# Optimization experiments

Hardware: AMD Instinct MI355X
Metric: run time of the kernel (lower is better)

The kernel has to match this reference:

```python
import jax, jax.numpy as jnp
from jax import lax
import numpy as np

D_MODEL = 1024
BATCH = 8
SEQ = 2048
DEPTH = 1

MEM_LEN = 256
HEAD_DIM = 64
NSA_HEADS = 16
NSA_KV_GROUPS = 4
NSA_HPG = NSA_HEADS // NSA_KV_GROUPS
CMP_LEN = 32
CMP_STRIDE = 16
CMP_HIDDEN = 256
SEL_BLOCK = 64
SEL_TOPK = 8
WINDOW = 512
Q_BLOCK = 128
ROPE_THETA = 500000.0
ROPE_DIM = HEAD_DIM // 4
RNN_WIDTH = D_MODEL
RNN_BLOCKS = 16
RNN_BLOCK_DIM = RNN_WIDTH // RNN_BLOCKS
CONV_WIDTH = 4
RGLRU_C = 8.0
XATTN_HEADS = 4
XATTN_WIDTH = XATTN_HEADS * HEAD_DIM
D_FF = 4 * D_MODEL
N_BRANCHES = 3
RMS_EPS = 1e-6

NSA_Q = NSA_HEADS * HEAD_DIM
NSA_KV = NSA_KV_GROUPS * HEAD_DIM
NSA_GATES = NSA_HEADS * 3
IN_WIDTHS = (NSA_Q, NSA_KV, NSA_KV, NSA_KV, NSA_KV, NSA_KV, NSA_KV, NSA_GATES,
             RNN_WIDTH, RNN_WIDTH, XATTN_WIDTH, N_BRANCHES * D_MODEL)
D_IN = sum(IN_WIDTHS)


def rms_norm(x, g):
    xf = x.astype(jnp.float32)
    y = xf * lax.rsqrt(jnp.mean(xf * xf, axis=-1, keepdims=True) + RMS_EPS)
    return (y * g.astype(jnp.float32)).astype(x.dtype)


def masked_softmax(s, mask):
    s = jnp.where(mask, s.astype(jnp.float32), -jnp.inf)
    m = jnp.max(s, axis=-1, keepdims=True)
    m = jnp.where(jnp.isfinite(m), m, 0.0)
    e = jnp.exp(s - m)
    return e / jnp.maximum(jnp.sum(e, axis=-1, keepdims=True), 1e-30)


def rope_tables(pos):
    inv = 1.0 / (ROPE_THETA ** (jnp.arange(0, ROPE_DIM, 2, dtype=jnp.float32) / ROPE_DIM))
    ang = pos.astype(jnp.float32)[:, None] * inv[None, :]
    return jnp.cos(ang), jnp.sin(ang)


def apply_partial_rope(x, cos, sin):
    half = ROPE_DIM // 2
    xf = x.astype(jnp.float32)
    x1 = xf[..., :half]
    x2 = xf[..., half:ROPE_DIM]
    out = jnp.concatenate([x1 * cos - x2 * sin, x2 * cos + x1 * sin, xf[..., ROPE_DIM:]], axis=-1)
    return out.astype(x.dtype)


def cmp_to_sel_weights(n_cmp, n_sel):
    c0 = np.arange(n_cmp)[:, None] * CMP_STRIDE
    s0 = np.arange(n_sel)[None, :] * SEL_BLOCK
    ov = np.clip(np.minimum(c0 + CMP_LEN, s0 + SEL_BLOCK) - np.maximum(c0, s0), 0, None)
    return (ov / CMP_LEN).astype(np.float32)


def compress_blocks(kv, pos_emb, w1, w2):
    B, G, S, hd = kv.shape
    n_cmp = (S - CMP_LEN) // CMP_STRIDE + 1
    idx = jnp.arange(n_cmp)[:, None] * CMP_STRIDE + jnp.arange(CMP_LEN)[None, :]
    blocks = kv[:, :, idx, :] + pos_emb
    flat = blocks.reshape(B, G, n_cmp, CMP_LEN * hd)
    return jax.nn.gelu(flat @ w1) @ w2


def nsa_mixer(q, k_c, v_c, k_s, v_s, k_w, v_w, gates):
    B, G, Hg, S, hd = q.shape
    n_cmp = k_c.shape[2]
    n_sel = S // SEL_BLOCK
    n_top = min(SEL_TOPK, n_sel)
    nq = S // Q_BLOCK
    scale = HEAD_DIM ** -0.5
    c2s = jnp.asarray(cmp_to_sel_weights(n_cmp, n_sel))
    cmp_end = jnp.arange(n_cmp) * CMP_STRIDE + (CMP_LEN - 1)
    ks_blocks = k_s.reshape(B, G, n_sel, SEL_BLOCK, hd)
    vs_blocks = v_s.reshape(B, G, n_sel, SEL_BLOCK, hd)
    kw_pad = jnp.pad(k_w, ((0, 0), (0, 0), (WINDOW, 0), (0, 0)))
    vw_pad = jnp.pad(v_w, ((0, 0), (0, 0), (WINDOW, 0), (0, 0)))
    bi = jnp.arange(B)[:, None, None, None]
    gi = jnp.arange(G)[None, :, None, None]
    blk_ids = jnp.arange(n_sel)

    def block(args):
        i, q_b, g_b = args
        t = i * Q_BLOCK + jnp.arange(Q_BLOCK)
        s_c = jnp.einsum('bghqd,bgnd->bghqn', q_b, k_c) * scale
        p_c = masked_softmax(s_c, cmp_end[None, :] <= t[:, None])
        o_c = jnp.einsum('bghqn,bgnd->bghqd', p_c.astype(q_b.dtype), v_c)
        imp = jnp.einsum('bghqn,ns->bgqs', p_c, c2s)
        cur = (t // SEL_BLOCK)[:, None]
        forced = (blk_ids == 0) | (blk_ids == cur) | (blk_ids == cur - 1)
        future = blk_ids * SEL_BLOCK > t[:, None]
        imp = jnp.where(forced, jnp.inf, jnp.where(future, -jnp.inf, imp))
        _, idx = lax.top_k(imp, n_top)
        k_g = ks_blocks[bi, gi, idx]
        v_g = vs_blocks[bi, gi, idx]
        key_pos = (idx[..., None] * SEL_BLOCK + jnp.arange(SEL_BLOCK)).reshape(B, G, 1, Q_BLOCK, n_top * SEL_BLOCK)
        s_s = jnp.einsum('bghqd,bgqkld->bghqkl', q_b, k_g).reshape(B, G, Hg, Q_BLOCK, n_top * SEL_BLOCK) * scale
        p_s = masked_softmax(s_s, key_pos <= t[:, None])
        o_s = jnp.einsum('bghqkl,bgqkld->bghqd',
                         p_s.astype(q_b.dtype).reshape(B, G, Hg, Q_BLOCK, n_top, SEL_BLOCK), v_g)
        start = i * Q_BLOCK
        k_b = lax.dynamic_slice_in_dim(kw_pad, start, Q_BLOCK + WINDOW, axis=2)
        v_b = lax.dynamic_slice_in_dim(vw_pad, start, Q_BLOCK + WINDOW, axis=2)
        w_pos = start - WINDOW + jnp.arange(Q_BLOCK + WINDOW)
        mask_w = (w_pos[None, :] <= t[:, None]) & (w_pos[None, :] > t[:, None] - WINDOW)
        s_w = jnp.einsum('bghqd,bgkd->bghqk', q_b, k_b) * scale
        p_w = masked_softmax(s_w, mask_w)
        o_w = jnp.einsum('bghqk,bgkd->bghqd', p_w.astype(q_b.dtype), v_b)
        return g_b[..., 0:1] * o_c + g_b[..., 1:2] * o_s + g_b[..., 2:3] * o_w

    q_blocks = jnp.moveaxis(q.reshape(B, G, Hg, nq, Q_BLOCK, hd), 3, 0)
    g_blocks = jnp.moveaxis(gates.reshape(B, G, Hg, nq, Q_BLOCK, 3), 3, 0)
    out = lax.map(block, (jnp.arange(nq), q_blocks, g_blocks))
    out = jnp.moveaxis(out, 0, 3).reshape(B, G, Hg, S, hd)
    return out.transpose(0, 3, 1, 2, 4).reshape(B, S, G * Hg * hd)


def causal_depthwise_conv(x, w, b):
    S = x.shape[1]
    xp = jnp.pad(x, ((0, 0), (CONV_WIDTH - 1, 0), (0, 0)))
    y = b
    for k in range(CONV_WIDTH):
        y = y + xp[:, k:k + S, :] * w[k]
    return y


def rg_lru(xr, w_a, b_a, w_i, b_i, lam):
    B, S, C = xr.shape
    xb = xr.reshape(B, S, RNN_BLOCKS, RNN_BLOCK_DIM)
    r = jax.nn.sigmoid(jnp.einsum('bsnk,nkj->bsnj', xb, w_a).reshape(B, S, C) + b_a)
    gi = jax.nn.sigmoid(jnp.einsum('bsnk,nkj->bsnj', xb, w_i).reshape(B, S, C) + b_i)
    log_a = -RGLRU_C * r.astype(jnp.float32) * jax.nn.softplus(-lam.astype(jnp.float32))
    a = jnp.exp(log_a)
    mult = jnp.sqrt(-jnp.expm1(2.0 * log_a))
    u = mult * (gi * xr).astype(jnp.float32)

    def combine(c1, c2):
        a1, b1 = c1
        a2, b2 = c2
        return a1 * a2, a2 * b1 + b2

    _, h = lax.associative_scan(combine, (a, u), axis=1)
    return h.astype(xr.dtype)


def cross_attention(q_x, mem, g_mem, w_mem_kv, w_xo):
    B, S, _ = q_x.shape
    M = mem.shape[1]
    q = q_x.reshape(B, S, XATTN_HEADS, HEAD_DIM)
    kv = (rms_norm(mem, g_mem) @ w_mem_kv).reshape(B, M, 2, XATTN_HEADS, HEAD_DIM)
    s = jnp.einsum('bshd,bmhd->bhsm', q, kv[:, :, 0]) * (HEAD_DIM ** -0.5)
    p = jax.nn.softmax(s.astype(jnp.float32), axis=-1).astype(q.dtype)
    o = jnp.einsum('bhsm,bmhd->bshd', p, kv[:, :, 1]).reshape(B, S, XATTN_WIDTH)
    return o @ w_xo


def setup_inputs(seed: int = 0) -> dict:
    key = jax.random.key(seed)
    ks = jax.random.split(key, 32)
    L = DEPTH

    def nrm(k, shape, fan_in):
        return jax.random.normal(k, shape, jnp.float32) * (fan_in ** -0.5)

    def gain(k, shape):
        return 1.0 + 0.02 * jax.random.normal(k, shape, jnp.float32)

    def small(k, shape):
        return 0.02 * jax.random.normal(k, shape, jnp.float32)

    u = jax.random.uniform(ks[20], (L, RNN_WIDTH), jnp.float32, 0.9, 0.999) ** (1.0 / RGLRU_C)
    rg_lambda = jnp.log(u) - jnp.log1p(-u)
    return {
        "x": jax.random.normal(ks[0], (BATCH, SEQ, D_MODEL), jnp.float32),
        "mem": jax.random.normal(ks[1], (BATCH, MEM_LEN, D_MODEL), jnp.float32),
        "g_mix": gain(ks[2], (L, D_MODEL)),
        "w_in": nrm(ks[3], (L, D_MODEL, D_IN), D_MODEL),
        "cmp_pos_k": small(ks[4], (L, CMP_LEN, HEAD_DIM)),
        "cmp_pos_v": small(ks[5], (L, CMP_LEN, HEAD_DIM)),
        "w_cmp_k1": nrm(ks[6], (L, CMP_LEN * HEAD_DIM, CMP_HIDDEN), CMP_LEN * HEAD_DIM),
        "w_cmp_k2": nrm(ks[7], (L, CMP_HIDDEN, HEAD_DIM), CMP_HIDDEN),
        "w_cmp_v1": nrm(ks[8], (L, CMP_LEN * HEAD_DIM, CMP_HIDDEN), CMP_LEN * HEAD_DIM),
        "w_cmp_v2": nrm(ks[9], (L, CMP_HIDDEN, HEAD_DIM), CMP_HIDDEN),
        "conv_w": nrm(ks[10], (L, CONV_WIDTH, RNN_WIDTH), CONV_WIDTH),
        "conv_b": small(ks[11], (L, RNN_WIDTH)),
        "w_rg_a": nrm(ks[12], (L, RNN_BLOCKS, RNN_BLOCK_DIM, RNN_BLOCK_DIM), RNN_BLOCK_DIM),
        "b_rg_a": small(ks[13], (L, RNN_WIDTH)),
        "w_rg_i": nrm(ks[14], (L, RNN_BLOCKS, RNN_BLOCK_DIM, RNN_BLOCK_DIM), RNN_BLOCK_DIM),
        "b_rg_i": small(ks[15], (L, RNN_WIDTH)),
        "rg_lambda": rg_lambda,
        "g_mem": gain(ks[16], (L, D_MODEL)),
        "w_mem_kv": nrm(ks[17], (L, D_MODEL, 2 * XATTN_WIDTH), D_MODEL),
        "w_xo": nrm(ks[18], (L, XATTN_WIDTH, D_MODEL), XATTN_WIDTH),
        "w_o": nrm(ks[19], (L, D_MODEL, D_MODEL), D_MODEL),
        "g_mlp": gain(ks[21], (L, D_MODEL)),
        "w_up": nrm(ks[22], (L, D_MODEL, D_FF), D_MODEL),
        "w_down": nrm(ks[23], (L, D_FF, D_MODEL), D_FF),
        "g_final": gain(ks[24], (D_MODEL,)),
    }


def reference(x, mem, g_mix, w_in, cmp_pos_k, cmp_pos_v, w_cmp_k1, w_cmp_k2, w_cmp_v1, w_cmp_v2,
              conv_w, conv_b, w_rg_a, b_rg_a, w_rg_i, b_rg_i, rg_lambda, g_mem, w_mem_kv, w_xo,
              w_o, g_mlp, w_up, w_down, g_final):
    B, S, D = x.shape
    G, Hg, hd = NSA_KV_GROUPS, NSA_HPG, HEAD_DIM
    offsets = np.cumsum(IN_WIDTHS)[:-1].tolist()
    cos, sin = rope_tables(jnp.arange(S))
    n_cmp = (S - CMP_LEN) // CMP_STRIDE + 1
    cos_c, sin_c = rope_tables(jnp.arange(n_cmp) * CMP_STRIDE + (CMP_LEN - 1))

    def to_groups(t):
        return t.reshape(B, S, G, hd).transpose(0, 2, 1, 3)

    h = x
    for l in range(DEPTH):
        u = rms_norm(h, g_mix[l])
        z = u @ w_in[l]
        (q_n, kc_raw, vc_raw, k_s, v_s, k_w, v_w, nsa_g,
         x_rnn, g_rnn, q_x, merge_g) = jnp.split(z, offsets, axis=-1)

        q = q_n.reshape(B, S, G, Hg, hd).transpose(0, 2, 3, 1, 4)
        q = apply_partial_rope(q, cos, sin)
        k_s = apply_partial_rope(to_groups(k_s), cos, sin)
        k_w = apply_partial_rope(to_groups(k_w), cos, sin)
        k_c = compress_blocks(to_groups(kc_raw), cmp_pos_k[l], w_cmp_k1[l], w_cmp_k2[l])
        k_c = apply_partial_rope(k_c, cos_c, sin_c)
        v_c = compress_blocks(to_groups(vc_raw), cmp_pos_v[l], w_cmp_v1[l], w_cmp_v2[l])
# ... rest of the reference not shown
```

## Files before the change

kernel.hip:

```cpp
#include <hip/hip_runtime.h>
#include <hip/hip_cooperative_groups.h>
#include <cstdint>
#include <cstdio>
namespace cg = cooperative_groups;

#ifndef MULTI
#define MULTI 0
#endif

typedef unsigned short bf16_t;
typedef short bf16x8 __attribute__((ext_vector_type(8)));
typedef float f32x4 __attribute__((ext_vector_type(4)));
typedef __bf16 bfv2 __attribute__((ext_vector_type(2)));
typedef float f32x2 __attribute__((ext_vector_type(2)));
typedef unsigned u32x4 __attribute__((ext_vector_type(4)));
typedef unsigned u32x2 __attribute__((ext_vector_type(2)));
#define DEV __device__ __forceinline__
DEV int opaque_tid() { int t = threadIdx.x; asm volatile("" : "+v"(t)); return t; }
#define MFMA16(a, b, c) __builtin_amdgcn_mfma_f32_16x16x32_bf16((a), (b), (c), 0, 0, 0)

constexpr int T = 16384, S = 2048;
constexpr int ZW = 4480;
constexpr int C_Q = 0, C_KC = 1024, C_VC = 1280, C_KS = 1536, C_KW = 1792, C_XR = 2048, C_GR = 3072, C_QX = 4096, C_G = 4352;
constexpr int NCMP = 127;
// ... 466 lines not shown
            const float xcv = sXf[(16 * w + 4 * fq + j) * 17 + fr];
            const float rg = sigm(R[j] + ba), gi = sigm(I[j] + bi);
            const float la = rg * cl;
            const float a_ = __expf(la);
            const float mult = sqrtf(fmaxf(1.f - a_ * a_, 0.f));
            const float u = mult * gi * xcv;
            h = a_ * h + u; pcum *= a_;
            hl[j] = h; pc[j] = pcum;
        }
        float A = pcum, H = h;
        float A1 = __shfl_up(A, 16), H1 = __shfl_up(H, 16);
        if (fq >= 1) { H = A * H1 + H; A = A * A1; }
        float A2 = __shfl_up(A, 32), H2 = __shfl_up(H, 32);
        if (fq >= 2) { H = A * H2 + H; A = A * A2; }
        float Ax = __shfl_up(A, 16), Hx = __shfl_up(H, 16);
        const float Ae = fq == 0 ? 1.f : Ax, He = fq == 0 ? 0.f : Hx;
        if (fq == 3) { sSum[w * 16 + fr] = A; sSum[64 + w * 16 + fr] = H; }
        __syncthreads();
        if (chunk + 2 < 32) {
            const u32x4* xp = (const u32x4*)(xbase + (size_t)(tc + 128 + lt) * ZW); xm0 = xp[0]; xm1 = xp[1];
            if (tid < 12) { const u32x4* hp = (const u32x4*)(xbase + (size_t)(tc + 125 + lt) * ZW); xh0 = hp[0]; xh1 = hp[1]; }
        }
        float cin = carry, mycin = 0.f;
#pragma unroll
        for (int ww = 0; ww < 4; ++ww) {
            if (ww == w) mycin = cin;
            cin = sSum[ww * 16 + fr] * cin + sSum[64 + ww * 16 + fr];
        }
        carry = cin;
        const float sq = Ae * mycin + He;
#pragma unroll
        for (int j = 0; j < 4; ++j) {
            const float hfin = hl[j] + pc[j] * sq;
            const size_t grow = (size_t)(b * S + tc + 16 * w + 4 * fq + j);
            bf16_t* op = dry ? ((bf16_t*)(P.ws + W_YX) + grow * 1024 + n * 64 + 16 * ct + fr) : (ZA + grow * ZW + C_GR + n * 64 + 16 * ct + fr);
            *op = f2bf(gelu_t(bf2f(gv[j])) * hfin);
        }
    }
}

constexpr float EXPC = 0.125f * 1.4426950408889634f;
struct AttnAcc { f32x4 o[4][2]; float m[2], l[2]; };
DEV void attn_init(AttnAcc& a) {
#pragma unroll
    for (int d = 0; d < 4; ++d)
#pragma unroll
        for (int q = 0; q < 2; ++q) a.o[d][q] = (f32x4){0.f, 0.f, 0.f, 0.f};
    a.m[0] = a.m[1] = -INFINITY; a.l[0] = a.l[1] = 0.f;
}
DEV bf16x8 mk8(unsigned a, unsigned b, unsigned c, unsigned d) { u32x4 u = {a, b, c, d}; return __builtin_bit_cast(bf16x8, u); }

template <class MF>
DEV void attn_step(const bf16_t* sK, const bf16_t* sVt, int vstride, const bf16x8 (&qf)[2][2], AttnAcc& st, const MF& mf, int fr, int fq) {
    f32x4 s[4][2];
#pragma unroll
    for (int kt = 0; kt < 4; ++kt) {
        s[kt][0] = (f32x4){0.f, 0.f, 0.f, 0.f}; s[kt][1] = (f32x4){0.f, 0.f, 0.f, 0.f};
#pragma unroll
        for (int ks = 0; ks < 2; ++ks) {
            const bf16x8 kf = *(const bf16x8*)(sK + (16 * kt + fr) * 80 + 32 * ks + 8 * fq);
            s[kt][0] = MFMA16(kf, qf[0][ks], s[kt][0]);
            s[kt][1] = MFMA16(kf, qf[1][ks], s[kt][1]);
        }
    }
#pragma unroll
    for (int qt = 0; qt < 2; ++qt) {
        float mx = -INFINITY;
#pragma unroll
        for (int kt = 0; kt < 4; ++kt)
#pragma unroll
            for (int j = 0; j < 4; ++j) {
                const float v = mf(qt, 16 * kt + 4 * fq + j) ? s[kt][qt][j] : -INFINITY;
                s[kt][qt][j] = v; mx = fmaxf(mx, v);
            }
        mx = fmaxf(mx, __shfl_xor(mx, 16)); mx = fmaxf(mx, __shfl_xor(mx, 32));
        const float mn = fmaxf(st.m[qt], mx);
        float alpha = 1.f, msub = 0.f;
        if (mn != -INFINITY) { alpha = __builtin_amdgcn_exp2f((st.m[qt] - mn) * EXPC); msub = mn; }
        st.m[qt] = mn;
        float ps = 0.f;
#pragma unroll
        for (int kt = 0; kt < 4; ++kt)
#pragma unroll
            for (int j = 0; j < 4; ++j) { const float p = __builtin_amdgcn_exp2f((s[kt][qt][j] - msub) * EXPC); s[kt][qt][j] = p; ps += p; }
        st.l[qt] = st.l[qt] * alpha + ps;
#pragma unroll
        for (int dt = 0; dt < 4; ++dt) st.o[dt][qt] *= alpha;
    }
#pragma unroll
    for (int ks = 0; ks < 2; ++ks) {
        bf16x8 pf[2];
#pragma unroll
        for (int qt = 0; qt < 2; ++qt)
            pf[qt] = mk8(pk2(s[2 * ks][qt][0], s[2 * ks][qt][1]), pk2(s[2 * ks][qt][2], s[2 * ks][qt][3]),
                         pk2(s[2 * ks + 1][qt][0], s[2 * ks + 1][qt][1]), pk2(s[2 * ks + 1][qt][2], s[2 * ks + 1][qt][3]));
#pragma unroll
        for (int dt = 0; dt < 4; ++dt) {
            const u32x2 v0 = *(const u32x2*)(sVt + (16 * dt + fr) * vstride + 32 * ks + 4 * fq);
            const u32x2 v1 = *(const u32x2*)(sVt + (16 * dt + fr) * vstride + 32 * ks + 16 + 4 * fq);
            const bf16x8 vf = mk8(v0.x, v0.y, v1.x, v1.y);
            st.o[dt][0] = MFMA16(vf, pf[0], st.o[dt][0]);
            st.o[dt][1] = MFMA16(vf, pf[1], st.o[dt][1]);
        }
    }
}
DEV void attn_step_fast(const bf16_t* sK, const bf16_t* sVt, const bf16x8 (&qf)[2][2], AttnAcc& st, const float (&bitoff)[2], int fr, int fq) {
    f32x4 s[4][2];
#pragma unroll
    for (int kt = 0; kt < 4; ++kt) {
        s[kt][0] = (f32x4){0.f, 0.f, 0.f, 0.f}; s[kt][1] = (f32x4){0.f, 0.f, 0.f, 0.f};
#pragma unroll
        for (int ks = 0; ks < 2; ++ks) {
            const bf16x8 kf = *(const bf16x8*)(sK + (16 * kt + fr) * 80 + 32 * ks + 8 * fq);
            s[kt][0] = MFMA16(kf, qf[0][ks], s[kt][0]);
            s[kt][1] = MFMA16(kf, qf[1][ks], s[kt][1]);
        }
    }
#pragma unroll
    for (int qt = 0; qt < 2; ++qt) {
        float mx = fmaxf(fmaxf(s[0][qt][0], s[0][qt][1]), fmaxf(s[0][qt][2], s[0][qt][3]));
#pragma unroll
        for (int kt = 1; kt < 4; ++kt) mx = fmaxf(mx, fmaxf(fmaxf(s[kt][qt][0], s[kt][qt][1]), fmaxf(s[kt][qt][2], s[kt][qt][3])));
        mx = fmaxf(mx, __shfl_xor(mx, 16)); mx = fmaxf(mx, __shfl_xor(mx, 32));
        const float mn = fmaxf(st.m[qt], mx);
        const float alpha = __builtin_amdgcn_exp2f((st.m[qt] - mn) * EXPC);
        st.m[qt] = mn;
        const float off = bitoff[qt] - mn * EXPC;
        float ps = 0.f;
#pragma unroll
        for (int kt = 0; kt < 4; ++kt)
#pragma unroll
            for (int j = 0; j < 4; ++j) { const float p = __builtin_amdgcn_exp2f(fmaf(s[kt][qt][j], EXPC, off)); s[kt][qt][j] = p; ps += p; }
        st.l[qt] = st.l[qt] * alpha + ps;
#pragma unroll
        for (int dt = 0; dt < 4; ++dt) st.o[dt][qt] *= alpha;
    }
#pragma unroll
    for (int ks = 0; ks < 2; ++ks) {
        bf16x8 pf[2];
#pragma unroll
        for (int qt = 0; qt < 2; ++qt)
            pf[qt] = mk8(pk2(s[2 * ks][qt][0], s[2 * ks][qt][1]), pk2(s[2 * ks][qt][2], s[2 * ks][qt][3]),
                         pk2(s[2 * ks + 1][qt][0], s[2 * ks + 1][qt][1]), pk2(s[2 * ks + 1][qt][2], s[2 * ks + 1][qt][3]));
#pragma unroll
        for (int dt = 0; dt < 4; ++dt) {
            const u32x2 v0 = *(const u32x2*)(sVt + (16 * dt + fr) * 72 + 32 * ks + 4 * fq);
            const u32x2 v1 = *(const u32x2*)(sVt + (16 * dt + fr) * 72 + 32 * ks + 16 + 4 * fq);
            const bf16x8 vf = mk8(v0.x, v0.y, v1.x, v1.y);
            st.o[dt][0] = MFMA16(vf, pf[0], st.o[dt][0]);
            st.o[dt][1] = MFMA16(vf, pf[1], st.o[dt][1]);
        }
    }
}
DEV void attn_fold_out(bf16_t* const (&op)[2], const AttnAcc& st, const float (&gate)[2]) {
#pragma unroll
    for (int qt = 0; qt < 2; ++qt) {
        float l = st.l[qt];
        l += __shfl_xor(l, 16); l += __shfl_xor(l, 32);
        const float sc = gate[qt] * __builtin_amdgcn_rcpf(fmaxf(l, 1e-30f));
#pragma unroll
        for (int dt = 0; dt < 4; ++dt) {
            const uint2 pv = *(const uint2*)(op[qt] + 16 * dt);
            f32x4 r = st.o[dt][qt] * sc;
            r[0] += lo_f(pv.x); r[1] += hi_f(pv.x); r[2] += lo_f(pv.y); r[3] += hi_f(pv.y);
            *(uint2*)(op[qt] + 16 * dt) = make_uint2(pk2(r[0], r[1]), pk2(r[2], r[3]));
        }
    }
}
DEV void attn_fold(f32x4 (&tot)[4][2], const AttnAcc& st, const float (&gate)[2]) {
#pragma unroll
    for (int qt = 0; qt < 2; ++qt) {
        float l = st.l[qt];
        l += __shfl_xor(l, 16); l += __shfl_xor(l, 32);
        const float sc = gate[qt] * __builtin_amdgcn_rcpf(fmaxf(l, 1e-30f));
#pragma unroll
        for (int dt = 0; dt < 4; ++dt) tot[dt][qt] += st.o[dt][qt] * sc;
    }
}
DEV void ld64(u32x4 (&r)[2], const bf16_t* src, size_t sstride, int tid) {
#pragma unroll
    for (int i = 0; i < 2; ++i) { const int c = tid + 256 * i; r[i] = *(const u32x4*)(src + (size_t)(c >> 3) * sstride + (c & 7) * 8); }
}
DEV void st64(bf16_t* dst, const u32x4 (&r)[2], int tid, int stride) {
#pragma unroll
    for (int i = 0; i < 2; ++i) { const int c = tid + 256 * i; *(u32x4*)(dst + (c >> 3) * stride + (c & 7) * 8) = r[i]; }
}

#define OUTP(QT) ((dry ? (bf16_t*)(P.ws + W_YX) + (size_t)(b * S + tq[QT]) * 1024 : ZA + (size_t)(b * S + tq[QT]) * ZW + C_Q) + head * 64 + 4 * fq)
#define LOAD_GATE(G2, BR) float G2[2]; { G2[0] = bf2f(ZA[(size_t)(b * S + tq[0]) * ZW + C_G + head * 3 + (BR)]); G2[1] = bf2f(ZA[(size_t)(b * S + tq[1]) * ZW + C_G + head * 3 + (BR)]); }
struct MaskAll { DEV bool operator()(int, int) const { return true; } };
struct MaskSel { unsigned bit[2]; int t[2]; int k0; DEV bool operator()(int qt, int kk) const { return bit[qt] && (k0 + kk <= t[qt]); } };
struct MaskWin { int t[2]; int k0; DEV bool operator()(int qt, int kk) const { const int k = k0 + kk; return k <= t[qt] && k > t[qt] - 512; } };

DEV void xattn_job(const Params& P, int job, char* smem, bool dry) {
    char* aux = (char*)P.out;
    bf16_t* ZA = (bf16_t*)(P.ws + W_ZA);
    const int qb = job & 15, h = (job >> 4) & 3, b = job >> 6;
    bf16_t* sK = (bf16_t*)smem;
    bf16_t* sVt = sK + 64 * 80;
    const int tid = opaque_tid(), w = tid >> 6, lane = tid & 63, fr = lane & 15, fq = lane >> 4;
    const int t0 = qb * 128 + w * 32;
    bf16x8 qf[2][2];
#pragma unroll
    for (int qt = 0; qt < 2; ++qt)
#pragma unroll
        for (int ks = 0; ks < 2; ++ks) qf[qt][ks] = *(const bf16x8*)(ZA + (size_t)(b * S + t0 + 16 * qt + fr) * ZW + C_QX + h * 64 + 32 * ks + 8 * fq);
    const bf16_t* MK = (const bf16_t*)(aux + O_MEMK) + (size_t)(b * 4 + h) * 256 * 64;
    const bf16_t* MVT = (const bf16_t*)(aux + O_MEMVT) + (size_t)(b * 4 + h) * 64 * 256;
    AttnAcc st; attn_init(st);
    u32x4 rk[2], rv[2];
    ld64(rk, MK, 64, tid); ld64(rv, MVT, 256, tid);
#pragma unroll 1
    for (int jb = 0; jb < 4; ++jb) {
        __syncthreads();
        st64(sK, rk, tid, 80); st64(sVt, rv, tid, 72);
        __syncthreads();
        if (jb + 1 < 4) { ld64(rk, MK + (size_t)(jb + 1) * 64 * 64, 64, tid); ld64(rv, MVT + (jb + 1) * 64, 256, tid); }
        __builtin_amdgcn_sched_barrier(0);
        { const float z2[2] = {0.f, 0.f}; attn_step_fast(sK, sVt, qf, st, z2, fr, fq); }
    }
    f32x4 tot[4][2];
#pragma unroll
    for (int dt = 0; dt < 4; ++dt) { tot[dt][0] = (f32x4){0.f, 0.f, 0.f, 0.f}; tot[dt][1] = (f32x4){0.f, 0.f, 0.f, 0.f}; }
    const float one[2] = {1.f, 1.f};
    attn_fold(tot, st, one);
#pragma unroll
    for (int qt = 0; qt < 2; ++qt)
#pragma unroll
        for (int dt = 0; dt < 4; ++dt)
            *(uint2*)((dry ? (bf16_t*)(P.ws + W_Y) + (size_t)(b * S + t0 + 16 * qt + fr) * 1024 : ZA + (size_t)(b * S + t0 + 16 * qt + fr) * ZW + C_QX) + h * 64 + 16 * dt + 4 * fq) =
                make_uint2(pk2(tot[dt][qt][0], tot[dt][qt][1]), pk2(tot[dt][qt][2], tot[dt][qt][3]));
}

DEV void nsa_job(const Params& P, int job, char* smem, bool dry) {
    char* aux = (char*)P.out;
    bf16_t* ZA = (bf16_t*)(P.ws + W_ZA);
    const int bg = job & 31, qb = 63 - (job >> 5), b = bg >> 2, g = bg & 3, t0 = qb * 32;
    bf16_t* sK = (bf16_t*)smem;
    bf16_t* sVt = (bf16_t*)(smem + 20480);
    float* sImp = (float*)(smem + 20480 + 17408);
    unsigned* sSel = (unsigned*)(smem + 20480 + 17408 + 16384);
    const int tid = opaque_tid(), w = tid >> 6, lane = tid & 63, fr = lane & 15, fq = lane >> 4;
    const int head = g * 4 + w;
    int tq[2];
    bf16x8 qf[2][2];
#pragma unroll
    for (int qt = 0; qt < 2; ++qt) {
        tq[qt] = t0 + 16 * qt + fr;
        const bf16_t* rowp = ZA + (size_t)(b * S + tq[qt]) * ZW;
#pragma unroll
        for (int ks = 0; ks < 2; ++ks) qf[qt][ks] = *(const bf16x8*)(rowp + C_Q + head * 64 + 32 * ks + 8 * fq);
    }
    f32x4 tot[4][2];
#pragma unroll
    for (int dt = 0; dt < 4; ++dt) { tot[dt][0] = (f32x4){0.f, 0.f, 0.f, 0.f}; tot[dt][1] = (f32x4){0.f, 0.f, 0.f, 0.f}; }

    {
        const bf16_t* KC = (const bf16_t*)(aux + O_KC) + (size_t)bg * 128 * 64;
        const bf16_t* VCT = (const bf16_t*)(aux + O_VCT) + (size_t)bg * 64 * 128;
        __syncthreads();
#pragma unroll
        for (int i = 0; i < 4; ++i) {
            const int c = tid + 256 * i;
            { const int r = c >> 3, k = (c & 7) * 8; *(u32x4*)(sK + r * 80 + k) = *(const u32x4*)(KC + r * 64 + k); }
            { const int r = c >> 4, k = (c & 15) * 8; *(u32x4*)(sVt + r * 136 + k) = *(const u32x4*)(VCT + r * 128 + k); }
        }
        __syncthreads();
#pragma unroll
        for (int qt = 0; qt < 2; ++qt) {
            const float g0 = bf2f(ZA[(size_t)(b * S + tq[qt]) * ZW + C_G + head * 3 + 0]);
            f32x4 s[8];
#pragma unroll
            for (int kt = 0; kt < 8; ++kt) {
                s[kt] = (f32x4){0.f, 0.f, 0.f, 0.f};
#pragma unroll
                for (int ks = 0; ks < 2; ++ks) {
                    const bf16x8 kf = *(const bf16x8*)(sK + (16 * kt + fr) * 80 + 32 * ks + 8 * fq);
                    s[kt] = MFMA16(kf, qf[qt][ks], s[kt]);
                }
            }
            float mx = -INFINITY;
#pragma unroll
            for (int kt = 0; kt < 8; ++kt)
#pragma unroll
                for (int j = 0; j < 4; ++j) {
                    const int n = 16 * kt + 4 * fq + j;
                    const float v = (n < NCMP && 16 * n + 31 <= tq[qt]) ? s[kt][j] : -INFINITY;
                    s[kt][j] = v; mx = fmaxf(mx, v);
                }
            mx = fmaxf(mx, __shfl_xor(mx, 16)); mx = fmaxf(mx, __shfl_xor(mx, 32));
            const float msub = (mx == -INFINITY) ? 0.f : mx;
            float ps = 0.f;
#pragma unroll
            for (int kt = 0; kt < 8; ++kt)
#pragma unroll
                for (int j = 0; j < 4; ++j) { const float p = __builtin_amdgcn_exp2f((s[kt][j] - msub) * EXPC); s[kt][j] = p; ps += p; }
            ps += __shfl_xor(ps, 16); ps += __shfl_xor(ps, 32);
            const float inv = __builtin_amdgcn_rcpf(fmaxf(ps, 1e-30f));
            float bprev = 0.f;
#pragma unroll
            for (int kt = 0; kt < 8; ++kt) {
                s[kt] *= inv;
                const float a = s[kt][0] + s[kt][1] + s[kt][2] + 0.5f * s[kt][3];
                const float bq = 0.5f * s[kt][3];
                const float x = __shfl(bq, (lane + 48) & 63);
                const float y = __shfl(bprev, (lane + 48) & 63);
                sImp[(w * 32 + 16 * qt + fr) * 32 + 4 * kt + fq] = a + (fq > 0 ? x : y);
                bprev = bq;
            }
#pragma unroll
            for (int ks = 0; ks < 4; ++ks) {
                const f32x4 pa = s[2 * ks] * g0, pb = s[2 * ks + 1] * g0;
                const bf16x8 pf = mk8(pk2(pa[0], pa[1]), pk2(pa[2], pa[3]), pk2(pb[0], pb[1]), pk2(pb[2], pb[3]));
#pragma unroll
                for (int dt = 0; dt < 4; ++dt) {
                    const u32x2 v0 = *(const u32x2*)(sVt + (16 * dt + fr) * 136 + 32 * ks + 4 * fq);
                    const u32x2 v1 = *(const u32x2*)(sVt + (16 * dt + fr) * 136 + 32 * ks + 16 + 4 * fq);
                    tot[dt][qt] = MFMA16(mk8(v0.x, v0.y, v1.x, v1.y), pf, tot[dt][qt]);
                }
            }
            __builtin_amdgcn_sched_barrier(0);
        }
    }
#pragma unroll
    for (int qt = 0; qt < 2; ++qt) {
        bf16_t* op = (dry ? (bf16_t*)(P.ws + W_YX) + (size_t)(b * S + tq[qt]) * 1024 : ZA + (size_t)(b * S + tq[qt]) * ZW + C_Q) + head * 64 + 4 * fq;
#pragma unroll
        for (int dt = 0; dt < 4; ++dt) *(uint2*)(op + 16 * dt) = pk4(tot[dt][qt]);
    }
    __syncthreads();
    {
        float myv[4];
#pragma unroll
        for (int i = 0; i < 4; ++i) {
            const int pidx = tid + 256 * i, q = pidx >> 5, m = pidx & 31;
            const int t = t0 + q, cur = t >> 6;
            const float sum = ((sImp[(0 * 32 + q) * 32 + m] + sImp[(1 * 32 + q) * 32 + m]) + sImp[(2 * 32 + q) * 32 + m]) + sImp[(3 * 32 + q) * 32 + m];
            const bool forced = (m == 0) || (m == cur) || (m == cur - 1);
            const bool future = m * 64 > t;
            myv[i] = forced ? INFINITY : (future ? -INFINITY : sum);
        }
        if (tid == 0) sSel[32] = 0u;
        __syncthreads();
#pragma unroll
        for (int i = 0; i < 4; ++i) { const int pidx = tid + 256 * i; sImp[pidx] = myv[i]; }
        __syncthreads();
        unsigned wun = 0u;
#pragma unroll
        for (int i = 0; i < 4; ++i) {
            const int pidx = tid + 256 * i, q = pidx >> 5, m = pidx & 31;
            const float v = myv[i];
            int rank = 0;
#pragma unroll
            for (int m2 = 0; m2 < 32; ++m2) {
                const float o = sImp[q * 32 + m2];
                rank += (o > v || (o == v && m2 < m)) ? 1 : 0;
            }
            const bool selb = (rank < 8) && (v > -INFINITY);
            const unsigned long long bal = __ballot(selb);
            const unsigned mk = (unsigned)(bal >> (32 * (lane >> 5)));
            if ((lane & 31) == 0) sSel[q] = mk;
            wun |= (unsigned)bal | (unsigned)(bal >> 32);
        }
        if (lane == 0) atomicOr(&sSel[32], wun);
    }
    __syncthreads();
    const unsigned uni = sSel[32];
    const int jmax = (t0 + 31) >> 6;
    {
        AttnAcc st; attn_init(st);
        const bf16_t* Kb = ZA + (size_t)(b * S) * ZW + C_KS + g * 64;
        const bf16_t* Vb = (const bf16_t*)(P.ws + W_VST) + (size_t)bg * 64 * S;
        unsigned rem = uni & ((2u << jmax) - 1u);
        u32x4 rk[2], rv[2];
        if (rem) { const int j0 = __builtin_ctz(rem); ld64(rk, Kb + (size_t)(j0 * 64) * ZW, ZW, tid); ld64(rv, Vb + j0 * 64, S, tid); }
#pragma unroll 1
        while (rem) {
            const int jb = __builtin_ctz(rem);
            rem &= rem - 1u;
            __syncthreads();
            st64(sK, rk, tid, 80); st64(sVt, rv, tid, 72);
            __syncthreads();
            if (rem) { const int jn = __builtin_ctz(rem); ld64(rk, Kb + (size_t)(jn * 64) * ZW, ZW, tid); ld64(rv, Vb + jn * 64, S, tid); }
            __builtin_amdgcn_sched_barrier(0);
            if (jb * 64 + 63 <= t0) {
                const float bo[2] = {((sSel[fr] >> jb) & 1u) ? 0.f : -INFINITY, ((sSel[16 + fr] >> jb) & 1u) ? 0.f : -INFINITY};
                attn_step_fast(sK, sVt, qf, st, bo, fr, fq);
            } else {
                MaskSel mf; mf.bit[0] = (sSel[fr] >> jb) & 1u; mf.bit[1] = (sSel[16 + fr] >> jb) & 1u; mf.t[0] = tq[0]; mf.t[1] = tq[1]; mf.k0 = jb * 64;
                attn_step(sK, sVt, 72, qf, st, mf, fr, fq);
            }
        }
        { LOAD_GATE(g1, 1) bf16_t* const op2[2] = {OUTP(0), OUTP(1)}; attn_fold_out(op2, st, g1); }
    }
    {
        AttnAcc st; attn_init(st);
        const bf16_t* Kb = ZA + (size_t)(b * S) * ZW + C_KW + g * 64;
        const bf16_t* Vb = (const bf16_t*)(P.ws + W_VWT) + (size_t)bg * 64 * S;
#pragma unroll
        for (int qt = 0; qt < 2; ++qt) {
            const int npad = 511 - tq[qt];
            if (npad > 0) { st.m[qt] = 0.f; st.l[qt] = (fq == 0) ? (float)npad : 0.f; }
        }
        int jlo = t0 - 511; jlo = jlo < 0 ? 0 : (jlo >> 6);
        u32x4 rk[2], rv[2];
        ld64(rk, Kb + (size_t)(jlo * 64) * ZW, ZW, tid); ld64(rv, Vb + jlo * 64, S, tid);
#pragma unroll 1
        for (int jb = jlo; jb <= jmax; ++jb) {
            __syncthreads();
            st64(sK, rk, tid, 80); st64(sVt, rv, tid, 72);
            __syncthreads();
            if (jb < jmax) { ld64(rk, Kb + (size_t)((jb + 1) * 64) * ZW, ZW, tid); ld64(rv, Vb + (jb + 1) * 64, S, tid); }
            __builtin_amdgcn_sched_barrier(0);
            if (jb * 64 + 63 <= t0 && jb * 64 > t0 + 31 - 512) {
                const float z2[2] = {0.f, 0.f};
                attn_step_fast(sK, sVt, qf, st, z2, fr, fq);
            } else {
                MaskWin mf; mf.t[0] = tq[0]; mf.t[1] = tq[1]; mf.k0 = jb * 64;
                attn_step(sK, sVt, 72, qf, st, mf, fr, fq);
            }
        }
        { LOAD_GATE(g2, 2) bf16_t* const op2[2] = {OUTP(0), OUTP(1)}; attn_fold_out(op2, st, g2); }
    }
}


#define XB_TMO      128
#define XB_XCNT(j)  (256  + 64 * (j))
#define XB_XSUB(j)  (1280 + 64 * (j))
#define XB_XGEN(j)  (2304 + 64 * (j))
#define XB_TOP      3328
#define XB_TOPGEN   3392
#define XCD_BAR_WORDS 3456
#define XB_SPIN_CAP (1u << 18)
#define LAS __attribute__((address_space(3)))
DEV unsigned xb_ld(unsigned* p) { return __hip_atomic_load(p, __ATOMIC_RELAXED, __HIP_MEMORY_SCOPE_AGENT); }
DEV unsigned xb_add(unsigned* p, unsigned v) { return __hip_atomic_fetch_add(p, v, __ATOMIC_RELAXED, __HIP_MEMORY_SCOPE_AGENT); }
DEV unsigned xb_xcc_id() { return (unsigned)__builtin_amdgcn_s_getreg((3 << 11) | 20) & 0xFu; }
#define XB_SPIN(cond, bar) do { unsigned _sp = 0; while (cond) { __builtin_amdgcn_s_sleep(1); \
    if ((++_sp & 255u) == 0u) { if (xb_ld(&(bar)[XB_TMO])) break; if (_sp > XB_SPIN_CAP) { atomicAdd(&(bar)[XB_TMO], 1u); break; } } } } while (0)
struct XcdBarrier { unsigned* bar; unsigned x; volatile LAS unsigned* st; };
DEV XcdBarrier xcd_barrier_post(unsigned* bar, volatile LAS unsigned* st) {
    XcdBarrier b; b.bar = bar; b.x = xb_xcc_id(); b.st = st;
    if (threadIdx.x == 0) (void)xb_add(&bar[XB_XCNT(b.x)], 1u);
    return b;
}
DEV void xcd_barrier_complete(unsigned* bar, unsigned x, unsigned& nloc, unsigned& nx) {
    const unsigned G = gridDim.x * gridDim.y * gridDim.z;
    unsigned sum, cnt, mine, sp = 0u;
    for (;;) {
        sum = 0u; cnt = 0u; mine = 0u;
#pragma unroll
        for (unsigned j = 0; j < 16; ++j) { const unsigned c = xb_ld(&bar[XB_XCNT(j)]); sum += c; cnt += (c > 0u) ? 1u : 0u; mine = (j == x) ? c : mine; }
        if (sum == G) break;
        __builtin_amdgcn_s_sleep(1);
        if ((++sp & 255u) == 0u) { if (xb_ld(&bar[XB_TMO])) break; if (sp > XB_SPIN_CAP) { atomicAdd(&bar[XB_TMO], 1u); break; } }
    }
    nloc = mine > 0u ? mine : 1u; nx = cnt > 0u ? cnt : 1u;
}
DEV void xcd_barrier(const XcdBarrier& b) {
    asm volatile("s_waitcnt vmcnt(0)" ::: "memory");
    __syncthreads();
    if (threadIdx.x == 0) {
        unsigned* bar = b.bar;
        __builtin_amdgcn_s_waitcnt(0);
        unsigned nloc = b.st[0], nx = b.st[1];
        if (nloc == 0u) { xcd_barrier_complete(bar, b.x, nloc, nx); b.st[0] = nloc; b.st[1] = nx; }
        const unsigned old = xb_add(&bar[XB_XSUB(b.x)], 1u);
        const unsigned gen = old / nloc;
        if (old + 1u == (gen + 1u) * nloc) {
            __builtin_amdgcn_fence(__ATOMIC_RELEASE, "agent");
            asm volatile("s_waitcnt vmcnt(0)" ::: "memory");
            const unsigned og = xb_add(&bar[XB_TOP], 1u);
            const unsigned tg = og / nx;
            if (og + 1u == (tg + 1u) * nx) xb_add(&bar[XB_TOPGEN], 1u);
            else XB_SPIN(xb_ld(&bar[XB_TOPGEN]) == tg, bar);
            __builtin_amdgcn_fence(__ATOMIC_ACQUIRE, "agent");
            xb_add(&bar[XB_XGEN(b.x)], 1u);
            asm volatile("s_waitcnt vmcnt(0)" ::: "memory");
        } else {
            XB_SPIN(xb_ld(&bar[XB_XGEN(b.x)]) == gen, bar);
            __builtin_amdgcn_fence(__ATOMIC_ACQUIRE, "agent");
            asm volatile("s_waitcnt vmcnt(0)" ::: "memory");
        }
    }
    __syncthreads();
}
constexpr size_t W_BAR = 252 * MiB;

constexpr int NPHASE = 11;
constexpr int SMEM_BYTES = 61440;

template <int PH, bool DRY = false>
DEV void run_phase(const Params& P, char* smem) {
    const int nb = gridDim.x, bid = blockIdx.x;
    char* aux = (char*)P.out;
    char* ws = P.ws;
    bf16_t* ZA = (bf16_t*)(ws + W_ZA);
    if (PH == 0) {
        for (int job = bid; job < 4800 + 4096 + 512 + 64; job += nb) {
            int j = job;
            if (j < 4800) {
                bool done = false;
#define TR(SRC, LD, DSTOFF, KK, NN, MAP, BLK)                                                                                  \
    if (!done) { const int nrt = (NN) / 64, nt = nrt * ((KK) / 64);                                                              \
        if (j < nt) { transpose_tile((SRC), (LD), (bf16_t*)(aux + (DSTOFF)), (KK), (j % nrt) * 64, (j / nrt) * 64, (MAP), smem, (BLK) ? (NN) : 0); done = true; } else j -= nt; }
                TR(P.w_in, 7984, O_WTA, 1024, 4992, 1, 1)
                TR(P.w_in, 7984, O_WTB, 1024, 3072, 2, 1)
                TR(P.w_up, 4096, O_WTUP, 1024, 4096, 0, 1)
                TR(P.w_down, 1024, O_WTDN, 4096, 1024, 0, 1)
                TR(P.w_o, 1024, O_WTO, 1024, 1024, 0, 1)
                TR(P.w_xo, 1024, O_WTXO, 256, 1024, 0, 0)
                TR(P.w_mkv, 512, O_WTMKV, 1024, 512, 0, 0)
                TR(P.wk1, 256, O_WTCK1, 2048, 256, 0, 0)
                TR(P.wv1, 256, O_WTCV1, 2048, 256, 0, 0)
#undef TR
                if (!done) {
                    if (j < 16) transpose_tile(P.w_a + j * 4096, 64, (bf16_t*)(aux + O_WAT) + j * 4096, 64, 0, 0, 0, smem);
                    else { j -= 16; transpose_tile(P.w_i + j * 4096, 64, (bf16_t*)(aux + O_WIT) + j * 4096, 64, 0, 0, 0, smem); }
                }
                continue;
            }
            j -= 4800;
            if (j < 4096) { rownorm<false>(P.x, P.g_mix, (bf16_t*)(ws + W_U), nullptr, j * 4 + (threadIdx.x >> 6), true); continue; }
            j -= 4096;
            if (j < 512) { rownorm<false>(P.mem, P.g_mem, (bf16_t*)(aux + O_MEMN), nullptr, j * 4 + (threadIdx.x >> 6)); continue; }
            j -= 512;
            rope_job((float*)(aux + O_ROPEC), (float*)(aux + O_ROPES), j);
        }
    } else if (PH == 1) {
        const int nA = tile_count(39);
        for (int job = bid; job < 32 + nA; job += nb) {
            if (job < 32) {
                ALPlain al; al.A = (const bf16_t*)(aux + O_MEMN); al.lda = 1024; al.ks = 64;
                const int pm = job & 7, pn = job >> 3;
                if (pn < 2) { EpiMemKV<true> ep{(bf16_t*)(aux + O_MEMK), (bf16_t*)(aux + O_MEMVT)}; gemm_tile<8, 4, true>(al, (const bf16_t*)(aux + O_WTMKV), 1024, 64, 1024, pm, pn, ep, smem); }
                else { EpiMemKV<false> ep{(bf16_t*)(aux + O_MEMK), (bf16_t*)(aux + O_MEMVT)}; gemm_tile<8, 4, false>(al, (const bf16_t*)(aux + O_WTMKV), 1024, 64, 1024, pm, pn, ep, smem); }
            } else {
                int pm, pn;
                if (!tile_map(job - 32, 39, pm, pn)) continue;
                ALPlain al; al.A = (const bf16_t*)(ws + W_U); al.lda = 64; al.ks = 16384 * 64;
                if (pn < 35) { EpiZA<true> ep{ZA, (bf16_t*)(ws + W_VST), (bf16_t*)(ws + W_VWT), (const float*)(aux + O_ROPEC), (const float*)(aux + O_ROPES)};
                    gemm_tile<8, 4, true>(al, (const bf16_t*)(aux + O_WTA), 64, 4992 * 64, 1024, pm, pn, ep, smem); }
                else { EpiZA<false> ep{ZA, (bf16_t*)(ws + W_VST), (bf16_t*)(ws + W_VWT), (const float*)(aux + O_ROPEC), (const float*)(aux + O_ROPES)};
                    gemm_tile<8, 4, false>(al, (const bf16_t*)(aux + O_WTA), 64, 4992 * 64, 1024, pm, pn, ep, smem); }
            }
        }
    } else if (PH == 2) {
        for (int job = bid; job < 1280; job += nb) {
            if (job < 128) {
                const int j = job, which = j >> 6, pm = (j & 63) >> 1, pn = j & 1;
                float* sPos = (float*)(smem + 40960);
                __syncthreads();
                { const float* pg = which ? P.cpv : P.cpk; const int t8 = threadIdx.x * 8; *(float4*)(sPos + t8) = *(const float4*)(pg + t8); *(float4*)(sPos + t8 + 4) = *(const float4*)(pg + t8 + 4); }
                ALCmp al; al.ZA = ZA; al.spos = sPos; al.colbase = which ? C_VC : C_KC;
                EpiHid ep{(bf16_t*)(aux + (which ? O_HIDV : O_HIDK))};
                gemm_tile<4, 4, true>(al, (const bf16_t*)(aux + (which ? O_WTCV1 : O_WTCK1)), 2048, 64, 2048, pm, pn, ep, smem);
            } else if (job < 640) rnn_job(P, job - 128, smem, DRY);
            else if (job < 1024) xattn_job(P, job - 640, smem, DRY);
            else if (job >= 1152) xattn_job(P, job - 1152 + 384, smem, DRY);
        }
    } else if (PH == 3) {
        for (int job = bid; job < 2032; job += nb) cmp2_job(P, job);
    } else if (PH == 4) {
        for (int job = bid; job < 2048 + 512; job += nb) {
            if (job < 2048) nsa_job(P, job, smem, DRY);
            else if (!DRY) {
                int pm, pn;
                if (!tile_map(job - 2048, 8, pm, pn)) continue;
                ALPlain al; al.A = ZA + C_QX; al.lda = ZW; al.ks = 64;
                EpiBf<0> ep{(bf16_t*)(ws + W_YX), 1024};
                gemm_tile<8, 4, true>(al, (const bf16_t*)(aux + O_WTXO), 256, 64, 256, pm, pn, ep, smem);
// ... 106 lines not shown
```

Before: 1.393 ms.

## Remap NSA waves to share query rows across heads, double-buffer KV, skip unselected blocks

```diff
diff --git a/kernel.hip b/kernel.hip
--- a/kernel.hip
+++ b/kernel.hip
@@ -642,6 +642,45 @@
         }
     }
 }
+template <int QT>
+DEV void attn_half_fast(const bf16_t* sK, const bf16_t* sVt, const bf16x8 (&qf)[2][2], AttnAcc& st, float bitoff, int fr, int fq) {
+    f32x4 s[4];
+#pragma unroll
+    for (int kt = 0; kt < 4; ++kt) {
+        s[kt] = (f32x4){0.f, 0.f, 0.f, 0.f};
+#pragma unroll
+        for (int ks = 0; ks < 2; ++ks) {
+            const bf16x8 kf = *(const bf16x8*)(sK + (16 * kt + fr) * 80 + 32 * ks + 8 * fq);
+            s[kt] = MFMA16(kf, qf[QT][ks], s[kt]);
+        }
+    }
+    float mx = fmaxf(fmaxf(s[0][0], s[0][1]), fmaxf(s[0][2], s[0][3]));
+#pragma unroll
+    for (int kt = 1; kt < 4; ++kt) mx = fmaxf(mx, fmaxf(fmaxf(s[kt][0], s[kt][1]), fmaxf(s[kt][2], s[kt][3])));
+    mx = fmaxf(mx, __shfl_xor(mx, 16)); mx = fmaxf(mx, __shfl_xor(mx, 32));
+    const float mn = fmaxf(st.m[QT], mx);
+    const float alpha = __builtin_amdgcn_exp2f((st.m[QT] - mn) * EXPC);
+    st.m[QT] = mn;
+    const float off = bitoff - mn * EXPC;
+    float ps = 0.f;
+#pragma unroll
+    for (int kt = 0; kt < 4; ++kt)
+#pragma unroll
+        for (int j = 0; j < 4; ++j) { const float p = __builtin_amdgcn_exp2f(fmaf(s[kt][j], EXPC, off)); s[kt][j] = p; ps += p; }
+    st.l[QT] = st.l[QT] * alpha + ps;
+#pragma unroll
+    for (int dt = 0; dt < 4; ++dt) st.o[dt][QT] *= alpha;
+#pragma unroll
+    for (int ks = 0; ks < 2; ++ks) {
+        const bf16x8 pf = mk8(pk2(s[2 * ks][0], s[2 * ks][1]), pk2(s[2 * ks][2], s[2 * ks][3]), pk2(s[2 * ks + 1][0], s[2 * ks + 1][1]), pk2(s[2 * ks + 1][2], s[2 * ks + 1][3]));
+#pragma unroll
+        for (int dt = 0; dt < 4; ++dt) {
+            const u32x2 v0 = *(const u32x2*)(sVt + (16 * dt + fr) * 72 + 32 * ks + 4 * fq);
+            const u32x2 v1 = *(const u32x2*)(sVt + (16 * dt + fr) * 72 + 32 * ks + 16 + 4 * fq);
+            st.o[dt][QT] = MFMA16(mk8(v0.x, v0.y, v1.x, v1.y), pf, st.o[dt][QT]);
+        }
+    }
+}
 DEV void attn_fold_out(bf16_t* const (&op)[2], const AttnAcc& st, const float (&gate)[2]) {
 #pragma unroll
     for (int qt = 0; qt < 2; ++qt) {
@@ -728,15 +767,17 @@
     const int bg = job & 31, qb = 63 - (job >> 5), b = bg >> 2, g = bg & 3, t0 = qb * 32;
     bf16_t* sK = (bf16_t*)smem;
     bf16_t* sVt = (bf16_t*)(smem + 20480);
-    float* sImp = (float*)(smem + 20480 + 17408);
-    unsigned* sSel = (unsigned*)(smem + 20480 + 17408 + 16384);
+    float* sImp = (float*)(smem + 38912);
+    unsigned* sSel = (unsigned*)(smem + 38912 + 4096);
+    constexpr int KVBUF = 9728;
     const int tid = opaque_tid(), w = tid >> 6, lane = tid & 63, fr = lane & 15, fq = lane >> 4;
-    const int head = g * 4 + w;
+    const int head = g * 4 + (fr & 3);
+    const int qi0 = 8 * w + (fr >> 2);
     int tq[2];
     bf16x8 qf[2][2];
 #pragma unroll
     for (int qt = 0; qt < 2; ++qt) {
-        tq[qt] = t0 + 16 * qt + fr;
+        tq[qt] = t0 + qi0 + 4 * qt;
         const bf16_t* rowp = ZA + (size_t)(b * S + tq[qt]) * ZW;
 #pragma unroll
         for (int ks = 0; ks < 2; ++ks) qf[qt][ks] = *(const bf16x8*)(rowp + C_Q + head * 64 + 32 * ks + 8 * fq);
@@ -795,7 +836,9 @@
                 const float bq = 0.5f * s[kt][3];
                 const float x = __shfl(bq, (lane + 48) & 63);
                 const float y = __shfl(bprev, (lane + 48) & 63);
-                sImp[(w * 32 + 16 * qt + fr) * 32 + 4 * kt + fq] = a + (fq > 0 ? x : y);
+                float iv = a + (fq > 0 ? x : y);
+                iv += __shfl_xor(iv, 1); iv += __shfl_xor(iv, 2);
+                if ((fr & 3) == 0) sImp[(qi0 + 4 * qt) * 32 + 4 * kt + fq] = iv;
                 bprev = bq;
             }
 #pragma unroll
@@ -825,7 +868,7 @@
         for (int i = 0; i < 4; ++i) {
             const int pidx = tid + 256 * i, q = pidx >> 5, m = pidx & 31;
             const int t = t0 + q, cur = t >> 6;
-            const float sum = ((sImp[(0 * 32 + q) * 32 + m] + sImp[(1 * 32 + q) * 32 + m]) + sImp[(2 * 32 + q) * 32 + m]) + sImp[(3 * 32 + q) * 32 + m];
+            const float sum = sImp[q * 32 + m];
             const bool forced = (m == 0) || (m == cur) || (m == cur - 1);
             const bool future = m * 64 > t;
             myv[i] = forced ? INFINITY : (future ? -INFINITY : sum);
@@ -864,21 +907,27 @@
         unsigned rem = uni & ((2u << jmax) - 1u);
         u32x4 rk[2], rv[2];
         if (rem) { const int j0 = __builtin_ctz(rem); ld64(rk, Kb + (size_t)(j0 * 64) * ZW, ZW, tid); ld64(rv, Vb + j0 * 64, S, tid); }
+        __syncthreads();
+        int it = 0;
 #pragma unroll 1
         while (rem) {
             const int jb = __builtin_ctz(rem);
             rem &= rem - 1u;
-            __syncthreads();
-            st64(sK, rk, tid, 80); st64(sVt, rv, tid, 72);
+            bf16_t* sKb = (bf16_t*)smem + (it & 1) * KVBUF; bf16_t* sVb = sKb + 64 * 80; ++it;
+            st64(sKb, rk, tid, 80); st64(sVb, rv, tid, 72);
             __syncthreads();
             if (rem) { const int jn = __builtin_ctz(rem); ld64(rk, Kb + (size_t)(jn * 64) * ZW, ZW, tid); ld64(rv, Vb + jn * 64, S, tid); }
             __builtin_amdgcn_sched_barrier(0);
+            const unsigned b0 = (sSel[qi0] >> jb) & 1u, b1 = (sSel[qi0 + 4] >> jb) & 1u;
             if (jb * 64 + 63 <= t0) {
-                const float bo[2] = {((sSel[fr] >> jb) & 1u) ? 0.f : -INFINITY, ((sSel[16 + fr] >> jb) & 1u) ? 0.f : -INFINITY};
-                attn_step_fast(sK, sVt, qf, st, bo, fr, fq);
+                const bool need0 = __builtin_amdgcn_ballot_w64(b0 != 0u) != 0ull, need1 = __builtin_amdgcn_ballot_w64(b1 != 0u) != 0ull;
+                const float bo[2] = {b0 ? 0.f : -INFINITY, b1 ? 0.f : -INFINITY};
+                if (need0 && need1) attn_step_fast(sKb, sVb, qf, st, bo, fr, fq);
+                else if (need0) attn_half_fast<0>(sKb, sVb, qf, st, bo[0], fr, fq);
+                else if (need1) attn_half_fast<1>(sKb, sVb, qf, st, bo[1], fr, fq);
             } else {
-                MaskSel mf; mf.bit[0] = (sSel[fr] >> jb) & 1u; mf.bit[1] = (sSel[16 + fr] >> jb) & 1u; mf.t[0] = tq[0]; mf.t[1] = tq[1]; mf.k0 = jb * 64;
-                attn_step(sK, sVt, 72, qf, st, mf, fr, fq);
+                MaskSel mf; mf.bit[0] = b0; mf.bit[1] = b1; mf.t[0] = tq[0]; mf.t[1] = tq[1]; mf.k0 = jb * 64;
+                attn_step(sKb, sVb, 72, qf, st, mf, fr, fq);
             }
         }
         { LOAD_GATE(g1, 1) bf16_t* const op2[2] = {OUTP(0), OUTP(1)}; attn_fold_out(op2, st, g1); }
@@ -895,19 +944,20 @@
         int jlo = t0 - 511; jlo = jlo < 0 ? 0 : (jlo >> 6);
         u32x4 rk[2], rv[2];
         ld64(rk, Kb + (size_t)(jlo * 64) * ZW, ZW, tid); ld64(rv, Vb + jlo * 64, S, tid);
+        __syncthreads();
 #pragma unroll 1
         for (int jb = jlo; jb <= jmax; ++jb) {
-            __syncthreads();
-            st64(sK, rk, tid, 80); st64(sVt, rv, tid, 72);
+            bf16_t* sKb = (bf16_t*)smem + ((jb - jlo) & 1) * KVBUF; bf16_t* sVb = sKb + 64 * 80;
+            st64(sKb, rk, tid, 80); st64(sVb, rv, tid, 72);
             __syncthreads();
             if (jb < jmax) { ld64(rk, Kb + (size_t)((jb + 1) * 64) * ZW, ZW, tid); ld64(rv, Vb + (jb + 1) * 64, S, tid); }
             __builtin_amdgcn_sched_barrier(0);
             if (jb * 64 + 63 <= t0 && jb * 64 > t0 + 31 - 512) {
                 const float z2[2] = {0.f, 0.f};
-                attn_step_fast(sK, sVt, qf, st, z2, fr, fq);
+                attn_step_fast(sKb, sVb, qf, st, z2, fr, fq);
             } else {
                 MaskWin mf; mf.t[0] = tq[0]; mf.t[1] = tq[1]; mf.k0 = jb * 64;
-                attn_step(sK, sVt, 72, qf, st, mf, fr, fq);
+                attn_step(sKb, sVb, 72, qf, st, mf, fr, fq);
             }
         }
         { LOAD_GATE(g2, 2) bf16_t* const op2[2] = {OUTP(0), OUTP(1)}; attn_fold_out(op2, st, g2); }
```

Measured after the change: 1.375 ms. No clear change (-1.3%).
